# Performance work log

Hardware: AMD Instinct MI355X
Metric: run time of the kernel (lower is better)

The kernel has to match this reference:

```python
"""Hybrid YOCO-style decoder trunk: RWKV-7 time-mixing layers (self-decoder half) followed by
MoBA block-sparse attention layers (cross-decoder half) that all read ONE shared K/V produced
from the residual stream after the last RWKV-7 layer (including its FFN). Every sub-layer is a
pre-RMSNorm, adaLN-modulated (shift/scale/gate from a per-sequence conditioning vector c)
residual branch. Channel mixer: dense SwiGLU. Softmax attention is NoPE with per-head QK RMS-norm.

Inputs:  x (BATCH, SEQ, D_MODEL) float32, c (BATCH, D_MODEL) float32, plus parameters.
Output:  (BATCH, SEQ, D_MODEL).
"""
import jax, jax.numpy as jnp
from jax import lax

D_MODEL = 1024
BATCH = 4
SEQ = 8192
DEPTH = 2

N_A_LAYERS = max(1, DEPTH // 2)
N_B_LAYERS = DEPTH - N_A_LAYERS
HEAD_DIM = 64
N_HEADS_A = D_MODEL // HEAD_DIM
N_HEADS_B = D_MODEL // HEAD_DIM
DECAY_LORA = 64
AAA_LORA = 64
GATE_LORA = 160
N_SHIFT_MIX = 6
FFN_HIDDEN = -(-8 * D_MODEL // (3 * 256)) * 256
MOBA_BLOCK = 256
MOBA_TOPK = 3
Q_CHUNK = 16
NORM_EPS = 1e-6
GN_EPS = 64e-5
L2_EPS = 1e-12


def rms_norm(x, g):
    xf = x.astype(jnp.float32)
    y = xf * lax.rsqrt(jnp.mean(xf * xf, axis=-1, keepdims=True) + NORM_EPS)
    return (y * g.astype(jnp.float32)).astype(x.dtype)


def ada_params(c, w, b, n):
    m = jax.nn.silu(c) @ w + b
    return jnp.split(m[:, None, :], n, axis=-1)


def swiglu(h, w_gate, w_up, w_down):
    return (jax.nn.silu(h @ w_gate) * (h @ w_up)) @ w_down


def _rwkv7_step(S, inp):
    r, w, k, v, a, b = inp
    sa = jnp.einsum('bhij,bhj->bhi', S, a)
    S = S * w[:, :, None, :] + sa[..., None] * b[:, :, None, :] + v[..., None] * k[:, :, None, :]
    y = jnp.einsum('bhij,bhj->bhi', S, r)
    return S, y


def rwkv7_time_mix(h, mu, w_rkv, w0, w1, w2, a0, a1, a2, g1, g2, k_k, k_a, r_k, lnx_g, lnx_b, w_o):
    B, T, D = h.shape
    H, N = N_HEADS_A, HEAD_DIM
    heads = lambda z: z.reshape(B, T, H, N)
    h_prev = jnp.pad(h, ((0, 0), (1, 0), (0, 0)))[:, :-1]
    xs = h[None] + (h_prev - h)[None] * mu[:, None, None, :]
    r, k, v = jnp.einsum('sbtd,sde->sbte', xs[:3], w_rkv)
    xw, xa, xg = xs[3], xs[4], xs[5]
    w = -jax.nn.softplus(-(w0 + jnp.tanh(xw @ w1) @ w2)) - 0.5
    a = jax.nn.sigmoid(a0 + (xa @ a1) @ a2)
    g = jax.nn.sigmoid(xg @ g1) @ g2
    kk = heads(k * k_k).astype(jnp.float32)
    kk = kk / jnp.maximum(jnp.sqrt(jnp.sum(kk * kk, axis=-1, keepdims=True)), L2_EPS)
    k = k * (1 + (a - 1) * k_a)
    decay = jnp.exp(-jnp.exp(w.astype(jnp.float32)))
    tm = lambda z: heads(z).astype(jnp.float32).transpose(1, 0, 2, 3)
    kk_t = kk.transpose(1, 0, 2, 3)
    seqs = (tm(r), tm(decay), tm(k), tm(v), -kk_t, kk_t * tm(a))
    S0 = jnp.zeros((B, H, N, N), jnp.float32)
    _, y = lax.scan(_rwkv7_step, S0, seqs)
    y = y.transpose(1, 0, 2, 3)
    mean = jnp.mean(y, axis=-1, keepdims=True)
    var = jnp.mean(jnp.square(y - mean), axis=-1, keepdims=True)
    yn = ((y - mean) * lax.rsqrt(var + GN_EPS)).reshape(B, T, D)
    yn = (yn * lnx_g.astype(jnp.float32) + lnx_b.astype(jnp.float32)).astype(h.dtype)
    bonus = jnp.sum(heads(r) * heads(k) * r_k, axis=-1, keepdims=True) * heads(v)
    return ((yn + bonus.reshape(B, T, D)) * g) @ w_o


def shared_kv(x, c, kv_norm_g, kv_w_ada, kv_b_ada, kv_w_k, kv_w_v, k_norm_g):
    B, T, D = x.shape
    H, HD = N_HEADS_B, HEAD_DIM
    shift, scale = ada_params(c, kv_w_ada, kv_b_ada, 2)
    h = rms_norm(x, kv_norm_g) * (1 + scale) + shift
    k = rms_norm((h @ kv_w_k).reshape(B, T, H, HD), k_norm_g)
    v = (h @ kv_w_v).reshape(B, T, H, HD)
    nb = -(-T // MOBA_BLOCK)
    pad = nb * MOBA_BLOCK - T
    to_blocks = lambda z: jnp.pad(z, ((0, 0), (0, pad), (0, 0), (0, 0))).reshape(
        B, nb, MOBA_BLOCK, H, HD).transpose(0, 3, 1, 2, 4)
    kb, vb = to_blocks(k), to_blocks(v)
    kmean = jnp.mean(kb.astype(jnp.float32), axis=3).astype(kb.dtype)
    return kb, vb, kmean


def moba_attention(h, w_q, q_norm_g, kb, vb, kmean, w_o):
    B, T, D = h.shape
    H, HD = N_HEADS_B, HEAD_DIM
    nb = kb.shape[2]
    topk = min(MOBA_TOPK, nb)
    nc = T // Q_CHUNK
    sm_scale = HEAD_DIM ** -0.5
    q = rms_norm((h @ w_q).reshape(B, T, H, HD), q_norm_g)
    q_chunks = q.reshape(B, nc, Q_CHUNK, H, HD).transpose(1, 0, 3, 2, 4)
    bi = jnp.arange(B)[:, None, None, None]
    hi = jnp.arange(H)[None, :, None, None]
    slot = jnp.arange(topk)
    blocks = jnp.arange(nb)
    key_off = jnp.arange(MOBA_BLOCK)
    q_off = jnp.arange(Q_CHUNK)

    def chunk(args):
        qc, ci = args
        t0 = ci * Q_CHUNK
        blk = t0 // MOBA_BLOCK
        gate = jnp.einsum('bhqd,bhnd->bhqn', qc, kmean).astype(jnp.float32)
        gate = jnp.where(blocks < blk, gate, -jnp.inf)
        _, idx = lax.top_k(gate, topk)
        k_sel = kb[bi, hi, idx]
        v_sel = vb[bi, hi, idx]
        s_sel = jnp.einsum('bhqd,bhqskd->bhqsk', qc, k_sel).astype(jnp.float32) * sm_scale
        s_sel = jnp.where((slot < blk)[:, None], s_sel, -jnp.inf)
        k_own = lax.dynamic_index_in_dim(kb, blk, axis=2, keepdims=False)
        v_own = lax.dynamic_index_in_dim(vb, blk, axis=2, keepdims=False)
        s_own = jnp.einsum('bhqd,bhkd->bhqk', qc, k_own).astype(jnp.float32) * sm_scale
        causal = (blk * MOBA_BLOCK + key_off)[None, :] <= (t0 + q_off)[:, None]
        s_own = jnp.where(causal, s_own, -jnp.inf)
        s = jnp.concatenate([s_sel.reshape(B, H, Q_CHUNK, topk * MOBA_BLOCK), s_own], axis=-1)
        p = jax.nn.softmax(s, axis=-1).astype(vb.dtype)
        p_sel = p[..., :topk * MOBA_BLOCK].reshape(B, H, Q_CHUNK, topk, MOBA_BLOCK)
        p_own = p[..., topk * MOBA_BLOCK:]
        return (jnp.einsum('bhqsk,bhqskd->bhqd', p_sel, v_sel)
                + jnp.einsum('bhqk,bhkd->bhqd', p_own, v_own))

    o = lax.map(chunk, (q_chunks, jnp.arange(nc)))
    o = o.transpose(1, 0, 3, 2, 4).reshape(B, T, D)
    return o @ w_o


def setup_inputs(seed: int = 0) -> dict:
    key = jax.random.key(seed)
    ks = iter(jax.random.split(key, 40))
    f32 = jnp.float32
    D, F, NA, NBL, HD = D_MODEL, FFN_HIDDEN, N_A_LAYERS, N_B_LAYERS, HEAD_DIM
    nrm = lambda shape, s: jax.random.normal(next(ks), shape, f32) * s
    uni = lambda shape, lo, hi: jax.random.uniform(next(ks), shape, f32, lo, hi)
    return {
        "x": nrm((BATCH, SEQ, D), 1.0),
        "c": nrm((BATCH, D), 1.0),
        "norm_g": 1.0 + nrm((DEPTH, 2, D), 0.1),
        "w_ada": nrm((DEPTH, 2, D, 3 * D), 0.5 * D ** -0.5),
        "b_ada": nrm((DEPTH, 2, 3 * D), 0.02),
        "rw_mu": uni((NA, N_SHIFT_MIX, D), 0.0, 1.0),
        "rw_w_rkv": nrm((NA, 3, D, D), D ** -0.5),
        "rw_w0": uni((NA, D), -6.0, 0.0),
        "rw_w1": nrm((NA, D, DECAY_LORA), D ** -0.5),
        "rw_w2": nrm((NA, DECAY_LORA, D), 0.5 * DECAY_LORA ** -0.5),
        "rw_a0": nrm((NA, D), 0.5),
        "rw_a1": nrm((NA, D, AAA_LORA), D ** -0.5),
        "rw_a2": nrm((NA, AAA_LORA, D), AAA_LORA ** -0.5),
        "rw_g1": nrm((NA, D, GATE_LORA), D ** -0.5),
        "rw_g2": nrm((NA, GATE_LORA, D), GATE_LORA ** -0.5),
        "rw_k_k": 0.85 + nrm((NA, D), 0.1),
        "rw_k_a": 1.0 + nrm((NA, D), 0.1),
        "rw_r_k": nrm((NA, N_HEADS_A, HD), 0.1),
        "rw_lnx_g": 1.0 + nrm((NA, D), 0.1),
        "rw_lnx_b": nrm((NA, D), 0.02),
        "rw_w_o": nrm((NA, D, D), D ** -0.5),
        "ffn_w_gate": nrm((DEPTH, D, F), D ** -0.5),
        "ffn_w_up": nrm((DEPTH, D, F), D ** -0.5),
        "ffn_w_down": nrm((DEPTH, F, D), F ** -0.5),
        "kv_norm_g": 1.0 + nrm((D,), 0.1),
        "kv_w_ada": nrm((D, 2 * D), 0.5 * D ** -0.5),
        "kv_b_ada": nrm((2 * D,), 0.02),
        "kv_w_k": nrm((D, D), D ** -0.5),
        "kv_w_v": nrm((D, D), D ** -0.5),
        "k_norm_g": 1.0 + nrm((HD,), 0.1),
        "mb_w_q": nrm((NBL, D, D), D ** -0.5),
        "mb_q_norm_g": 1.0 + nrm((NBL, HD), 0.1),
        "mb_w_o": nrm((NBL, D, D), D ** -0.5),
    }


def reference(x, c, norm_g, w_ada, b_ada, rw_mu, rw_w_rkv, rw_w0, rw_w1, rw_w2, rw_a0, rw_a1, rw_a2,
              rw_g1, rw_g2, rw_k_k, rw_k_a, rw_r_k, rw_lnx_g, rw_lnx_b, rw_w_o,
              ffn_w_gate, ffn_w_up, ffn_w_down, kv_norm_g, kv_w_ada, kv_b_ada, kv_w_k, kv_w_v,
              k_norm_g, mb_w_q, mb_q_norm_g, mb_w_o):
    kb = vb = kmean = None
    for i in range(DEPTH):
        shift, scale, gate = ada_params(c, w_ada[i, 0], b_ada[i, 0], 3)
        h = rms_norm(x, norm_g[i, 0]) * (1 + scale) + shift
        if i < N_A_LAYERS:
            j = i
            mix = rwkv7_time_mix(h, rw_mu[j], rw_w_rkv[j], rw_w0[j], rw_w1[j], rw_w2[j],
                                 rw_a0[j], rw_a1[j], rw_a2[j], rw_g1[j], rw_g2[j],
                                 rw_k_k[j], rw_k_a[j], rw_r_k[j], rw_lnx_g[j], rw_lnx_b[j], rw_w_o[j])
        else:
            j = i - N_A_LAYERS
            mix = moba_attention(h, mb_w_q[j], mb_q_norm_g[j], kb, vb, kmean, mb_w_o[j])
        x = x + gate * mix
        shift, scale, gate = ada_params(c, w_ada[i, 1], b_ada[i, 1], 3)
        h = rms_norm(x, norm_g[i, 1]) * (1 + scale) + shift
        x = x + gate * swiglu(h, ffn_w_gate[i], ffn_w_up[i], ffn_w_down[i])
        if i == N_A_LAYERS - 1:
            kb, vb, kmean = shared_kv(x, c, kv_norm_g, kv_w_ada, kv_b_ada, kv_w_k, kv_w_v, k_norm_g)
    return x
```

## Files before the change

kernel.hip:

```cpp
#include <hip/hip_runtime.h>
#include <hip/hip_cooperative_groups.h>
#include <cstdio>
namespace cg = cooperative_groups;

typedef unsigned short u16;
typedef __attribute__((ext_vector_type(8))) short bf16x8;
typedef __attribute__((ext_vector_type(4))) float f32x4;

#ifndef SINGLE_LAUNCH
#define SINGLE_LAUNCH 1
#endif

constexpr int NT = 512;
constexpr int NWV = 8;
constexpr int DM = 1024, NB = 4, TT = 8192, MT = NB * TT, FF = 2816, NH = 16;
constexpr int MODLD = 14336;
constexpr size_t MiB = 1u << 20;
constexpr size_t M1 = 1048576;

constexpr size_t WT_RKV = 0;
constexpr size_t WT_W1 = WT_RKV + 3 * M1;
constexpr size_t WT_A1 = WT_W1 + 256 * 1024;
constexpr size_t WT_G1 = WT_A1 + 256 * 1024;
constexpr size_t WT_W2 = WT_G1 + 256 * 1024;
constexpr size_t WT_A2 = WT_W2 + 256 * 1024;
constexpr size_t WT_G2 = WT_A2 + 256 * 1024;
constexpr size_t WT_WO = WT_G2 + 256 * 1024;
constexpr size_t WT_GU = WT_WO + M1;
constexpr size_t WT_DN = WT_GU + 2 * 5632 * 1024;
constexpr size_t WT_KVK = WT_DN + 2 * 1024 * 2816;
constexpr size_t WT_KVV = WT_KVK + M1;
constexpr size_t WT_Q = WT_KVV + M1;
constexpr size_t WT_MBO = WT_Q + M1;
constexpr size_t WT_END = WT_MBO + M1;
static_assert(WT_END * 2 <= 52 * MiB, "wt region");
constexpr size_t OFF_MOD = 52 * MiB;
constexpr size_t OFF_CNT = OFF_MOD + 4 * MODLD * 4;
constexpr size_t OFF_KMEAN = OFF_CNT + 2048 * 4;
constexpr size_t OFF_LSE = 53 * MiB;
constexpr size_t OFF_SLOT0 = 64 * MiB;
#define SLOT(i) (OFF_SLOT0 + (size_t)(i) * 64 * MiB)
#define DSLOT(p, i) ((unsigned char*)(p).out + (size_t)(i) * 64 * MiB)

constexpr int STG_LD = 132;
constexpr int STG_BYTES = 128 * STG_LD * 4;
constexpr int SMEM_BYTES = 163840;

struct Params {
  const float* in[33];
  float* out;
  unsigned char* ws;
};

typedef __bf16 bf2v __attribute__((ext_vector_type(2)));
typedef float f2v __attribute__((ext_vector_type(2)));
__device__ __forceinline__ unsigned pack2(float a, float b) {
  f2v f = {a, b};
  bf2v r = __builtin_convertvector(f, bf2v);
  return __builtin_bit_cast(unsigned, r);
}
__device__ __forceinline__ u16 f2bf(float f) { return (u16)(pack2(f, 0.f) & 0xffffu); }
__device__ __forceinline__ float bf2f(u16 h) { return __uint_as_float(((unsigned)h) << 16); }
__device__ __forceinline__ float bflo(unsigned x) { return __uint_as_float(x << 16); }
__device__ __forceinline__ float bfhi(unsigned x) { return __uint_as_float(x & 0xffff0000u); }
__device__ __forceinline__ float frcp_(float x) { return __builtin_amdgcn_rcpf(x); }
__device__ __forceinline__ float sigmoidf_(float x) { return frcp_(1.f + __expf(-x)); }
__device__ __forceinline__ float siluf_(float x) { return x * frcp_(1.f + __expf(-x)); }
__device__ __forceinline__ float tanhf_(float x) { return 1.f - 2.f * frcp_(1.f + __expf(2.f * x)); }

template <int CTRL>
__device__ __forceinline__ float dppf(float x) {
  return __int_as_float(__builtin_amdgcn_update_dpp(0, __float_as_int(x), CTRL, 0xF, 0xF, true));
}
__device__ __forceinline__ float allreduce16(float x) {
  x += dppf<0xB1>(x);
  x += dppf<0x4E>(x);
  x += dppf<0x124>(x);
  x += dppf<0x128>(x);
  return x;
// ... 117 lines not shown
      } else {
        W = p.in[25]; bias = p.in[26]; ldw = 2048; nl0 = ncol0 - 12288;
      }
      float* sc = (float*)smem;
      float* red = (float*)(smem + 16384);
      const float* c = p.in[1];
      for (int i = tid; i < 4096; i += NT) sc[i] = siluf_(c[i]);
      __syncthreads();
      const int w = tid >> 6, lane = tid & 63;
      float a0 = 0, a1 = 0, a2 = 0, a3 = 0;
      const float* wp = W + (size_t)(w * 128) * ldw + nl0 + lane;
#pragma unroll 8
      for (int k = 0; k < 128; ++k) {
        float wv = wp[(size_t)k * ldw];
        int kk = w * 128 + k;
        a0 += sc[kk] * wv; a1 += sc[1024 + kk] * wv; a2 += sc[2048 + kk] * wv; a3 += sc[3072 + kk] * wv;
      }
      red[(w * 4 + 0) * 64 + lane] = a0; red[(w * 4 + 1) * 64 + lane] = a1;
      red[(w * 4 + 2) * 64 + lane] = a2; red[(w * 4 + 3) * 64 + lane] = a3;
      __syncthreads();
      if (tid < 256) {
        int b = tid >> 6;
        float s = 0.f;
#pragma unroll
        for (int ww = 0; ww < 8; ++ww) s += red[(ww * 4 + b) * 64 + lane];
        float* mod = (float*)(p.ws + OFF_MOD);
        mod[b * MODLD + ncol0 + lane] = s + bias[nl0 + lane];
      }
      __syncthreads();
    }
  }
}

__device__ __forceinline__ void phase_norm(const float* __restrict__ x, const float* __restrict__ g1, const float* __restrict__ mod,
                           int sh1, int sc1, u16* __restrict__ o1,
                           const float* __restrict__ g2, int sh2, int sc2, u16* __restrict__ o2) {
  const int lane = threadIdx.x & 63;
  const int gw = blockIdx.x * NWV + (threadIdx.x >> 6);
  const int nw = gridDim.x * NWV;
  for (int row = gw; row < MT; row += nw) {
    const float4* xp = (const float4*)(x + (size_t)row * DM);
    float4 v[4];
    float ss = 0.f;
#pragma unroll
    for (int i = 0; i < 4; ++i) {
      v[i] = xp[lane + 64 * i];
      ss += v[i].x * v[i].x + v[i].y * v[i].y + v[i].z * v[i].z + v[i].w * v[i].w;
    }
    ss = wave_sum(ss);
    const float rs = rsqrtf(ss * (1.f / DM) + 1e-6f);
    const int b = row >> 13;
    const float* mb = mod + (size_t)b * MODLD;
#pragma unroll
    for (int i = 0; i < 4; ++i) {
      const int c = (lane + 64 * i) * 4;
      float4 gg = *(const float4*)(g1 + c);
      float4 sh = *(const float4*)(mb + sh1 + c);
      float4 sc = *(const float4*)(mb + sc1 + c);
      uint2 o;
      o.x = pack2(v[i].x * rs * gg.x * (1.f + sc.x) + sh.x, v[i].y * rs * gg.y * (1.f + sc.y) + sh.y);
      o.y = pack2(v[i].z * rs * gg.z * (1.f + sc.z) + sh.z, v[i].w * rs * gg.w * (1.f + sc.w) + sh.w);
      *(uint2*)(o1 + (size_t)row * DM + c) = o;
      if (o2) {
        float4 gg2 = *(const float4*)(g2 + c);
        float4 sh_ = *(const float4*)(mb + sh2 + c);
        float4 sc_ = *(const float4*)(mb + sc2 + c);
        uint2 q;
        q.x = pack2(v[i].x * rs * gg2.x * (1.f + sc_.x) + sh_.x, v[i].y * rs * gg2.y * (1.f + sc_.y) + sh_.y);
        q.y = pack2(v[i].z * rs * gg2.z * (1.f + sc_.z) + sh_.z, v[i].w * rs * gg2.w * (1.f + sc_.w) + sh_.w);
        *(uint2*)(o2 + (size_t)row * DM + c) = q;
      }
    }
  }
}

__device__ __forceinline__ void phase_norm_xs(const Params& p) {
  const float* x = p.in[0];
  const float* g1 = p.in[2];
  const float* mod = (const float*)(p.ws + OFF_MOD);
// ... 63 lines not shown
      }
#pragma unroll
      for (int s6 = 0; s6 < 6; ++s6) {
        float o[8];
#pragma unroll
        for (int e = 0; e < 8; ++e) o[e] = h[e] + d[e] * muv[s6][ch][e];
        *(uint4*)((u16*)(p.ws + SLOT(s6)) + (size_t)row * DM + col) = pack8(o);
      }
    }
#pragma unroll
    for (int i = 0; i < 4; ++i) { v[i] = vn[i]; u[i] = un[i]; }
  }
}

enum { EPI_BF16 = 0, EPI_TANH, EPI_SIG, EPI_DECAY, EPI_AK, EPI_RESID, EPI_SWIGLU, EPI_HEADNORM, EPI_VT };
struct Epi {
  u16* o16; float* o32; const float* res; const float* gate; int ldo;
  const float* v0; const float* v1; const float* v2;
  u16* kbuf; u16* kkbuf; u16* abbuf;
};

constexpr int G_BK = 64, G_HALF = 128, G_HT = G_HALF * G_BK;

__device__ __forceinline__ int lds_byte(int r, int c) {
  int st = (r >> 4) * 2 + (c >> 5), rr = r & 15, cc = c & 31, ob = rr * 64 + cc * 2;
  return st * 1024 + (ob ^ (((ob >> 9) & 1) << 5));
}
__device__ __forceinline__ void stage_rc(int b, int& R, int& C) {
  int st = b / 1024, sb = b % 1024, swz = sb ^ (((sb >> 9) & 1) << 5);
  R = (st >> 1) * 16 + swz / 64; C = (st & 1) * 32 + (swz % 64) / 2;
}

#define IS(x) ((((EPISET) >> (x)) & 1) && epi == (x))
template <int EPISET, bool PF = false>
__device__ __forceinline__ void gemm_tile(const u16* __restrict__ A, const u16* __restrict__ Bt, const int K,
                                          const int brow, const int bcol, const int epi, const Epi& e, unsigned char* smem,
                                          const bool pf_first = true, const bool pf_next = false, const int nbrow = 0, const int nbcol = 0) {
  u16* shm = (u16*)smem;
#define SA(b, h) (shm + ((b) * 2 + (h)) * G_HT)
#define SB(b, h) (shm + (4 + (b) * 2 + (h)) * G_HT)
#define STAGE(P, BASE, br, kt) do { const char* _gb = (const char*)((BASE) + (long)(br) * K + (long)(kt) * G_BK); \
      __builtin_amdgcn_global_load_lds((const unsigned*)(_gb + (size_t)voff), \
        (__attribute__((address_space(3))) unsigned*)((char*)(P) + threadIdx.x * 16), 16, 0, 0); \
      __builtin_amdgcn_global_load_lds((const unsigned*)(_gb + (size_t)K * 128 + (size_t)voff), \
        (__attribute__((address_space(3))) unsigned*)((char*)(P) + threadIdx.x * 16 + 8192), 16, 0, 0); } while (0)
#define LDA(dst, b, h) for (int m = 0; m < 4; ++m) for (int k = 0; k < 2; ++k) \
    dst[m][k] = *reinterpret_cast<const bf16x8*>((char*)SA(b, h) + lds_byte(wr * 64 + m * 16 + fr, k * 32 + fq * 8))
#define LDB(dst, b, h) for (int n = 0; n < 2; ++n) for (int k = 0; k < 2; ++k) \
    dst[n][k] = *reinterpret_cast<const bf16x8*>((char*)SB(b, h) + lds_byte(wc * 32 + n * 16 + fr, k * 32 + fq * 8))
#define MMA(ai, bj, At_, Bt_) do { __builtin_amdgcn_s_setprio(1); \
    for (int m = 0; m < 4; ++m) for (int n = 0; n < 2; ++n) for (int k = 0; k < 2; ++k) \
      acc[ai][bj][m][n] = __builtin_amdgcn_mfma_f32_16x16x32_bf16(At_[m][k], Bt_[n][k], acc[ai][bj][m][n], 0, 0, 0); \
    __builtin_amdgcn_s_setprio(0); } while (0)
#define WAIT_V(n) asm volatile("s_waitcnt vmcnt(" #n ")" ::: "memory")
#define WAIT_L(n) asm volatile("s_waitcnt lgkmcnt(" #n ")" ::: "memory")
#define BAR __builtin_amdgcn_s_barrier()
#define SCHED __builtin_amdgcn_sched_barrier(0)
  const int tid = threadIdx.x;
  const int wid = tid >> 6, lane = tid & 63, wr = wid >> 2, wc = wid & 3, fr = lane & 15, fq = lane >> 4;
  f32x4 acc[2][2][4][2] = {};
  bf16x8 At[4][2], B0[2][2], B1[2][2];
  int nt = K / G_BK;
  asm volatile("" : "+s"(nt));
  unsigned voff;
  { int _r, _c; stage_rc(tid * 16, _r, _c); voff = (unsigned)(_r * K + _c) * 2u; }
  if (!PF || pf_first) {
    __syncthreads();
    STAGE(SB(0, 0), Bt, bcol, 0); STAGE(SA(0, 0), A, brow, 0);
    STAGE(SB(0, 1), Bt, bcol + G_HALF, 0); STAGE(SA(0, 1), A, brow + G_HALF, 0);
  } else {
    WAIT_L(0); BAR;
  }
  if (wr == 1) BAR;
  WAIT_V(4); BAR;
  STAGE(SB(1, 0), Bt, bcol, 1); STAGE(SA(1, 0), A, brow, 1); STAGE(SB(1, 1), Bt, bcol + G_HALF, 1);
  WAIT_V(6); BAR;
#pragma unroll 1
  for (int t = 0; t < nt - 2; t += 2) {
    LDB(B0, 0, 0); SCHED; LDA(At, 0, 0); STAGE(SA(1, 1), A, brow + G_HALF, t + 1);
    WAIT_L(8); BAR; WAIT_L(0); MMA(0, 0, At, B0); BAR; SCHED;
    LDB(B1, 0, 1); STAGE(SB(0, 0), Bt, bcol, t + 2);
    BAR; WAIT_L(0); MMA(0, 1, At, B1); BAR;
    LDA(At, 0, 1); STAGE(SA(0, 0), A, brow, t + 2);
    BAR; WAIT_L(0); MMA(1, 0, At, B0); BAR; SCHED;
    STAGE(SB(0, 1), Bt, bcol + G_HALF, t + 2);
    WAIT_V(6); BAR; MMA(1, 1, At, B1); BAR;
    LDB(B0, 1, 0); SCHED; LDA(At, 1, 0); STAGE(SA(0, 1), A, brow + G_HALF, t + 2);
    WAIT_L(8); BAR; WAIT_L(0); MMA(0, 0, At, B0); BAR; SCHED;
    LDB(B1, 1, 1); STAGE(SB(1, 0), Bt, bcol, t + 3);
    BAR; WAIT_L(0); MMA(0, 1, At, B1); BAR;
    LDA(At, 1, 1); STAGE(SA(1, 0), A, brow, t + 3);
    BAR; WAIT_L(0); MMA(1, 0, At, B0); BAR; SCHED;
    STAGE(SB(1, 1), Bt, bcol + G_HALF, t + 3);
    WAIT_V(6); BAR; MMA(1, 1, At, B1); BAR;
  }
  { LDB(B0, 0, 0); LDA(At, 0, 0); STAGE(SA(1, 1), A, brow + G_HALF, nt - 1);
    BAR; WAIT_L(0); MMA(0, 0, At, B0); BAR;
    LDB(B1, 0, 1); BAR; WAIT_L(0); MMA(0, 1, At, B1); BAR;
    LDA(At, 0, 1); WAIT_V(4); BAR; WAIT_L(0); MMA(1, 0, At, B0); MMA(1, 1, At, B1); BAR; }
  { LDB(B0, 1, 0); LDA(At, 1, 0); WAIT_V(2); BAR; WAIT_L(0); MMA(0, 0, At, B0); BAR;
    LDB(B1, 1, 1); WAIT_V(0); BAR; WAIT_L(0); MMA(0, 1, At, B1); BAR;
    LDA(At, 1, 1); BAR; WAIT_L(0); MMA(1, 0, At, B0); MMA(1, 1, At, B1); BAR; }
  if (wr == 0) BAR;

  int tid_e;
  asm volatile("v_mov_b32 %0, %1" : "=v"(tid_e) : "v"(tid));
  const int wid_e = tid_e >> 6, lane_e = tid_e & 63, wr_e = wid_e >> 2, wc_e = wid_e & 3, fr_e = lane_e & 15, fq_e = lane_e >> 4;
#pragma unroll
  for (int ai = 0; ai < 2; ++ai)
#pragma unroll
    for (int bj = 0; bj < 2; ++bj) {
      const bool lastq = PF && (ai * 2 + bj) == 3;
      float* stg = lastq ? (float*)(smem + 98304) : (float*)(smem + ((ai * 2 + bj) & 1) * STG_BYTES);
      const int LD = lastq ? 128 : STG_LD;
      if (IS(EPI_VT)) {
#pragma unroll
        for (int m = 0; m < 4; ++m)
#pragma unroll
          for (int n = 0; n < 2; ++n) {
            f32x4 a4 = acc[ai][bj][m][n];
            *(float4*)(stg + (wc_e * 32 + n * 16 + fr_e) * LD + wr_e * 64 + m * 16 + fq_e * 4) = make_float4(a4[0], a4[1], a4[2], a4[3]);
          }
      } else {
#pragma unroll
        for (int m = 0; m < 4; ++m)
#pragma unroll
          for (int n = 0; n < 2; ++n)
#pragma unroll
            for (int j = 0; j < 4; ++j)
              stg[(wr_e * 64 + m * 16 + fq_e * 4 + j) * LD + wc_e * 32 + n * 16 + fr_e] = acc[ai][bj][m][n][j];
      }
      __syncthreads();
      if (lastq && pf_next) {
        STAGE(SB(0, 0), Bt, nbcol, 0); STAGE(SA(0, 0), A, nbrow, 0);
        STAGE(SB(0, 1), Bt, nbcol + G_HALF, 0); STAGE(SA(0, 1), A, nbrow + G_HALF, 0);
      }
      const int r0 = brow + ai * 128, c0 = bcol + bj * 128;
      if (IS(EPI_SWIGLU)) {
#pragma unroll
        for (int i = 0; i < 2; ++i) {
          const int item = tid_e + NT * i;
          const int row = item >> 3, o0 = (item & 7) * 8;
          const int gc = (o0 >> 4) * 32 + (o0 & 15);
          const float* sp = stg + row * LD + gc;
          float4 g0 = *(const float4*)(sp), g1 = *(const float4*)(sp + 4);
          float4 u0 = *(const float4*)(sp + 16), u1 = *(const float4*)(sp + 20);
          float o[8] = {siluf_(g0.x) * u0.x, siluf_(g0.y) * u0.y, siluf_(g0.z) * u0.z, siluf_(g0.w) * u0.w,
                        siluf_(g1.x) * u1.x, siluf_(g1.y) * u1.y, siluf_(g1.z) * u1.z, siluf_(g1.w) * u1.w};
          *(uint4*)(e.o16 + (size_t)(r0 + row) * FF + (c0 >> 1) + o0) = pack8(o);
        }
      } else if (IS(EPI_VT)) {
#pragma unroll 1
        for (int i = 0; i < 4; ++i) {
          const int item = tid_e + NT * i;
          const int kg = item & 15, dl = item >> 4;
          const float* sp = stg + dl * LD + kg * 8;
          float4 a = *(const float4*)sp, b4 = *(const float4*)(sp + 4);
          float o[8] = {a.x, a.y, a.z, a.w, b4.x, b4.y, b4.z, b4.w};
          const int tok = r0 + kg * 8;
          const int b = tok >> 13, t = tok & (TT - 1), nblk = t >> 8, key = t & 255;
          const int col = c0 + dl, h = col >> 6, d = col & 63;
          *(uint4*)(e.o16 + ((size_t)(((b * 16 + h) * 32 + nblk) * 64 + d)) * 256 + key) = pack8(o);
        }
      } else {
#pragma unroll 1
        for (int i = 0; i < 4; ++i) {
          const int row = (tid_e >> 4) + 32 * i, cg = tid_e & 15;
          const float* sp = stg + row * LD + cg * 8;
          float4 a = *(const float4*)sp, b4 = *(const float4*)(sp + 4);
          float v[8] = {a.x, a.y, a.z, a.w, b4.x, b4.y, b4.z, b4.w};
          const int grow = r0 + row, gcol = c0 + cg * 8;
          if (IS(EPI_BF16) || IS(EPI_TANH) || IS(EPI_SIG)) {
#pragma unroll
            for (int q = 0; q < 8; ++q) {
              if (IS(EPI_TANH)) v[q] = tanhf_(v[q]);
              if (IS(EPI_SIG)) v[q] = sigmoidf_(v[q]);
            }
            *(uint4*)(e.o16 + (size_t)grow * e.ldo + gcol) = pack8(v);
          } else if (IS(EPI_DECAY)) {
            float4 w0a = *(const float4*)(e.v0 + gcol), w0b = *(const float4*)(e.v0 + gcol + 4);
            float w0[8] = {w0a.x, w0a.y, w0a.z, w0a.w, w0b.x, w0b.y, w0b.z, w0b.w};
            float o[8];
#pragma unroll
            for (int q = 0; q < 8; ++q) {
              o[q] = __expf(-0.60653066f * sigmoidf_(w0[q] + v[q]));
            }
            float* op = e.o32 + (size_t)grow * DM + gcol;
            *(float4*)op = make_float4(o[0], o[1], o[2], o[3]);
            *(float4*)(op + 4) = make_float4(o[4], o[5], o[6], o[7]);
          } else if (IS(EPI_AK)) {
            const size_t off = (size_t)grow * DM + gcol;
            float kv[8]; unpack8(*(const uint4*)(e.kbuf + off), kv);
            float4 t0 = *(const float4*)(e.v0 + gcol), t1 = *(const float4*)(e.v0 + gcol + 4);
            float a0[8] = {t0.x, t0.y, t0.z, t0.w, t1.x, t1.y, t1.z, t1.w};
            t0 = *(const float4*)(e.v1 + gcol); t1 = *(const float4*)(e.v1 + gcol + 4);
            float kkc[8] = {t0.x, t0.y, t0.z, t0.w, t1.x, t1.y, t1.z, t1.w};
            t0 = *(const float4*)(e.v2 + gcol); t1 = *(const float4*)(e.v2 + gcol + 4);
            float kac[8] = {t0.x, t0.y, t0.z, t0.w, t1.x, t1.y, t1.z, t1.w};
            float kkv[8], ss = 0.f;
#pragma unroll
            for (int q = 0; q < 8; ++q) { kkv[q] = kv[q] * kkc[q]; ss += kkv[q] * kkv[q]; }
            ss += __shfl_xor(ss, 1); ss += __shfl_xor(ss, 2); ss += __shfl_xor(ss, 4);
            const float inv = fminf(__builtin_amdgcn_rsqf(ss), 1e12f);
            float o1[8], o2[8], o3[8];
#pragma unroll
            for (int q = 0; q < 8; ++q) {
              const float aa = sigmoidf_(a0[q] + v[q]);
              const float kkn = kkv[q] * inv;
              o1[q] = kv[q] * (1.f + (aa - 1.f) * kac[q]);
              o2[q] = kkn;
              o3[q] = kkn * aa;
            }
            *(uint4*)(e.kbuf + off) = pack8(o1);
            *(uint4*)(e.kkbuf + off) = pack8(o2);
            *(uint4*)(e.abbuf + off) = pack8(o3);
          } else if (IS(EPI_RESID)) {
            const size_t off = (size_t)grow * DM + gcol;
            const float* gp = e.gate + (size_t)(grow >> 13) * MODLD + gcol;
            float4 r0v = *(const float4*)(e.res + off), r1v = *(const float4*)(e.res + off + 4);
            float4 g0 = *(const float4*)gp, g1 = *(const float4*)(gp + 4);
            *(float4*)(e.o32 + off) = make_float4(r0v.x + g0.x * v[0], r0v.y + g0.y * v[1], r0v.z + g0.z * v[2], r0v.w + g0.w * v[3]);
            *(float4*)(e.o32 + off + 4) = make_float4(r1v.x + g1.x * v[4], r1v.y + g1.y * v[5], r1v.z + g1.z * v[6], r1v.w + g1.w * v[7]);
          } else if (IS(EPI_HEADNORM)) {
            float ss = 0.f;
#pragma unroll
            for (int q = 0; q < 8; ++q) ss += v[q] * v[q];
            ss += __shfl_xor(ss, 1); ss += __shfl_xor(ss, 2); ss += __shfl_xor(ss, 4);
            const float rs = rsqrtf(ss * (1.f / 64.f) + 1e-6f);
            float4 t0 = *(const float4*)(e.v0 + (gcol & 63)), t1 = *(const float4*)(e.v0 + (gcol & 63) + 4);
            float gn[8] = {t0.x, t0.y, t0.z, t0.w, t1.x, t1.y, t1.z, t1.w};
#pragma unroll
            for (int q = 0; q < 8; ++q) v[q] = v[q] * rs * gn[q];
            *(uint4*)(e.o16 + (size_t)grow * DM + gcol) = pack8(v);
          }
        }
      }
    }
}

#undef SA
#undef SB
#undef STAGE
#undef LDA
#undef LDB
#undef MMA
#undef WAIT_V
#undef WAIT_L
#undef BAR
#undef SCHED

__device__ __forceinline__ int tile_remap(int i) {
  const int G = gridDim.x;
  const int b = i % G, r = i / G;
  const int per = G >> 3;
  return r * G + (b & 7) * per + (b >> 3);
}

typedef float v2f __attribute__((ext_vector_type(2)));
constexpr int SC_TC = 16;
constexpr int SC_BUF = 5 * SC_TC * 64 * 4 + SC_TC * 16 * 4;
struct ScanRegs { uint4 a, b; float4 d; uint2 v; };

__device__ __forceinline__ void phase_scan(const Params& p, unsigned char* smem) {
  if (blockIdx.x >= 256) return;
  const int sb = blockIdx.x, bh = sb & 63, rg = sb >> 6;
  const int b = bh >> 4, h = bh & 15;
  const size_t base = (size_t)b * TT * DM + h * 64;
  const u16* Rb = (const u16*)(p.ws + SLOT(6));
  const u16* Kb = (const u16*)DSLOT(p, 0);
  const u16* Vb = (const u16*)DSLOT(p, 1);
  const u16* KKb = (const u16*)(p.ws + SLOT(3));
  const u16* ABb = (const u16*)(p.ws + SLOT(4));
  const float* DECb = (const float*)(p.ws + SLOT(1));
  u16* Yb = (u16*)(p.ws + SLOT(0));
  if (threadIdx.x >= 256) {
    const int tid = threadIdx.x - 256;
    const int ls = (tid & 127) >> 3, lc8 = tid & 7, pair = tid >> 7;
    const u16* pa = (pair ? KKb : Rb) + base + (size_t)ls * DM + lc8 * 8;
    const u16* pb = (pair ? ABb : Kb) + base + (size_t)ls * DM + lc8 * 8;
    const float* pd = DECb + base + (size_t)(tid >> 4) * DM + (tid & 15) * 4;
    const u16* pv = Vb + base + (size_t)((tid & 63) >> 2) * DM + rg * 16 + (tid & 3) * 4;
    auto gload = [&](ScanRegs& R, int t0) {
// ... 488 lines not shown
  const u16* wt = (const u16*)p.ws;
  u16* lora = (u16*)(p.ws + SLOT(0));
  TILE_LOOP(384) {
    const int tile = _i;
    if (tile >= 384) continue;
    const int j = tile >> 7, mt = tile & 127;
    Epi e{};
    e.o16 = lora + (size_t)j * MT * 256; e.ldo = 256;
    const u16* A = (const u16*)(p.ws + SLOT(3 + j));
    const u16* B = wt + WT_W1 + (size_t)j * 256 * 1024;
    const int epi = (j == 0) ? EPI_TANH : (j == 1) ? EPI_BF16 : EPI_SIG;
    gemm_tile<EB(EPI_TANH) | EB(EPI_BF16) | EB(EPI_SIG)>(A, B, DM, mt * 256, 0, epi, e, smem);
  }
}

__device__ __forceinline__ void phase_lora2(const Params& p, unsigned char* smem) {
  const u16* wt = (const u16*)p.ws;
  const u16* lora = (const u16*)(p.ws + SLOT(0));
  TILE_LOOP(1536) {
    const int tile = tile_remap(_i);
    if (tile >= 1536) continue;
    const int which = tile >> 9, rem = tile & 511, mt = rem >> 2, nt = rem & 3;
    Epi e{};
    e.o32 = (float*)(p.ws + SLOT(1));
    e.v0 = (which == 0) ? p.in[7] : p.in[10]; e.v1 = p.in[15]; e.v2 = p.in[16];
    e.kbuf = (u16*)DSLOT(p, 0); e.kkbuf = (u16*)(p.ws + SLOT(3)); e.abbuf = (u16*)(p.ws + SLOT(4));
    e.o16 = (u16*)(p.ws + SLOT(5)); e.ldo = DM;
    const int epi = (which == 0) ? EPI_DECAY : (which == 1) ? EPI_AK : EPI_BF16;
    gemm_tile<EB(EPI_DECAY) | EB(EPI_AK) | EB(EPI_BF16)>(lora + (size_t)which * MT * 256, wt + WT_W2 + (size_t)which * 256 * 1024, 256,
                                                        mt * 256, nt * 256, epi, e, smem);
  }
}

__device__ __forceinline__ void phase_resid(const Params& p, const u16* A, int K, const u16* Bt, const float* res, float* out, int gate_off, unsigned char* smem) {
  const float* mod = (const float*)(p.ws + OFF_MOD);
  TILE_LOOP(512) {
    const int tile = tile_remap(_i);
    if (tile >= 512) continue;
    const int mt = tile >> 2, nt = tile & 3;
    Epi e{};
    e.o32 = out; e.res = res; e.gate = mod + gate_off;
    gemm_tile<EB(EPI_RESID)>(A, Bt, K, mt * 256, nt * 256, EPI_RESID, e, smem);
  }
}

__device__ __forceinline__ void ffn_up_coords(int i, int& mt2, int& nt2) {
  const int tile = tile_remap(i);
  const int st = tile >> 5, w = tile & 31;
  if (st < 80) { mt2 = (st / 5) * 8 + (w >> 2); nt2 = (st % 5) * 4 + (w & 3); }
  else { mt2 = (st - 80) * 16 + (w >> 1); nt2 = 20 + (w & 1); }
}
__device__ __forceinline__ void phase_ffn_up(const Params& p, const u16* A, const u16* Bt, u16* act, unsigned char* smem) {
  const int G = gridDim.x, total = 128 * 22;
  for (int i = blockIdx.x; i < total; i += G) {
    int mt2, nt2, mtn = 0, ntn = 0;
    ffn_up_coords(i, mt2, nt2);
    const bool has_next = (i + G) < total;
    if (has_next) ffn_up_coords(i + G, mtn, ntn);
    Epi e{};
    e.o16 = act;
    gemm_tile<EB(EPI_SWIGLU), true>(A, Bt, DM, mt2 * 256, nt2 * 256, EPI_SWIGLU, e, smem,
                                    i == (int)blockIdx.x, has_next, mtn * 256, ntn * 256);
  }
  __syncthreads();
}

__device__ __forceinline__ void phase_qkv(const Params& p, unsigned char* smem) {
  const u16* wt = (const u16*)p.ws;
  TILE_LOOP(1536) {
    const int tile = tile_remap(_i);
    if (tile >= 1536) continue;
    const int which = tile >> 9, rem = tile & 511, mt = rem >> 2, nt = rem & 3;
    Epi e{};
    e.o16 = (u16*)(p.ws + (which == 0 ? SLOT(1) : which == 1 ? SLOT(2) : SLOT(4)));
    e.v0 = (which == 0) ? p.in[29] : p.in[31];
    const u16* A = (const u16*)(p.ws + (which == 2 ? SLOT(3) : SLOT(0)));
    const u16* B = wt + WT_KVK + (size_t)which * M1;
    const int epi = (which == 1) ? EPI_VT : EPI_HEADNORM;
    gemm_tile<EB(EPI_HEADNORM) | EB(EPI_VT)>(A, B, DM, mt * 256, nt * 256, epi, e, smem);
  }
}

constexpr int NPHASES = 21;
#ifdef ONLY_PHASE
#define PEN(k) ((k) == ONLY_PHASE)
#else
#define PEN(k) true
#endif
#define RUN(k, call) if (ph0 <= (k) && (k) < ph1) { if (PEN(k)) { call; } if ((k) + 1 < ph1) grid.sync(); }

__global__ void __launch_bounds__(512, 2) mega(Params p, int ph0, int ph1) {
  __shared__ __attribute__((aligned(16))) unsigned char smem[SMEM_BYTES];
  cg::grid_group grid = cg::this_grid();
  const float* mod = (const float*)(p.ws + OFF_MOD);
  const u16* wt = (const u16*)p.ws;
  RUN(0, phase_prep(p, smem))
  RUN(1, phase_norm_xs(p))
  RUN(2, phase_rkv(p, smem))
  RUN(3, phase_lora1(p, smem))
  RUN(4, phase_lora2(p, smem))
  RUN(5, phase_scan(p, smem))
  RUN(6, phase_gn(p))
  RUN(7, phase_resid(p, (const u16*)(p.ws + SLOT(0)), DM, wt + WT_WO, p.in[0], (float*)(p.ws + SLOT(1)), 2048, smem))
  RUN(8, phase_norm((const float*)(p.ws + SLOT(1)), p.in[2] + 1024, mod, 3072, 3072 + 1024, (u16*)(p.ws + SLOT(3)), nullptr, 0, 0, nullptr))
  RUN(9, phase_ffn_up(p, (const u16*)(p.ws + SLOT(3)), wt + WT_GU, (u16*)(p.ws + SLOT(4)), smem))
  RUN(10, phase_resid(p, (const u16*)(p.ws + SLOT(4)), FF, wt + WT_DN, (const float*)(p.ws + SLOT(1)), p.out, 3072 + 2048, smem))
  RUN(11, phase_norm(p.out, p.in[24], mod, 12288, 12288 + 1024, (u16*)(p.ws + SLOT(0)), p.in[2] + 2048, 6144, 6144 + 1024, (u16*)(p.ws + SLOT(3))))
  RUN(12, phase_qkv(p, smem))
  RUN(13, phase_kmean(p))
  RUN(14, phase_gate(p))
  RUN(15, phase_attn<false>(p, smem))
  RUN(16, phase_attn<true>(p, smem))
  RUN(17, phase_resid(p, (const u16*)(p.ws + SLOT(4)), DM, wt + WT_MBO, p.out, p.out, 6144 + 2048, smem))
  RUN(18, phase_norm(p.out, p.in[2] + 3072, mod, 9216, 9216 + 1024, (u16*)(p.ws + SLOT(0)), nullptr, 0, 0, nullptr))
  RUN(19, phase_ffn_up(p, (const u16*)(p.ws + SLOT(0)), wt + WT_GU + (size_t)5632 * 1024, (u16*)(p.ws + SLOT(1)), smem))
  RUN(20, phase_resid(p, (const u16*)(p.ws + SLOT(1)), FF, wt + WT_DN + (size_t)1024 * 2816, p.out, p.out, 9216 + 2048, smem))
}

extern "C" void kernel_launch(void* const* d_in, const int* in_sizes, int n_in, void* d_out, int out_size,
                              void* d_ws, size_t ws_size, hipStream_t stream) {
  static int grid_blocks = 0;
  if (!grid_blocks) {
    int dev = 0, cus = 0, per_cu = 0;
    (void)hipGetDevice(&dev);
    (void)hipDeviceGetAttribute(&cus, hipDeviceAttributeMultiprocessorCount, dev);
    (void)hipOccupancyMaxActiveBlocksPerMultiprocessor(&per_cu, mega, NT, 0);
    if (per_cu < 1) per_cu = 1;
    grid_blocks = cus;
    if (grid_blocks > cus * per_cu) grid_blocks = cus * per_cu;
    grid_blocks &= ~7;
  }
  Params p{};
  for (int i = 0; i < 33; ++i) p.in[i] = (const float*)d_in[i];
  p.out = (float*)d_out;
  p.ws = (unsigned char*)d_ws;
#if SINGLE_LAUNCH
  int ph0 = 0, ph1 = NPHASES;
  void* args[] = {&p, &ph0, &ph1};
  hipError_t e = hipLaunchCooperativeKernel((void*)mega, dim3(grid_blocks), dim3(NT), args, 0, stream);
  if (e != hipSuccess) fprintf(stderr, "cooperative launch failed: %s (grid %d)\n", hipGetErrorString(e), grid_blocks);
#else
  for (int ph = 0; ph < NPHASES; ++ph) mega<<<grid_blocks, NT, 0, stream>>>(p, ph, ph + 1);
#endif
}
```

Baseline: 4.212 ms.

## Store intermediate residual stream in bf16 and drop cross-tile prefetch in GEMM

Intermediate residual-stream tensors between sub-layers are now written and read as bf16 instead of fp32. The residual epilogue and the norm phases gain a bf16 path, and the output buffer is reused as bf16 scratch, which cuts the memory traffic of those phases. The FFN-up GEMM's next-tile prefetch during the epilogue is removed and it goes back to the plain tile loop. Shared memory is shrunk to two staging buffers. Keeping the residual in bf16 adds rounding error to the residual sum, and dropping the prefetch may expose load latency between tiles.

```diff
diff --git a/kernel.hip b/kernel.hip
--- a/kernel.hip
+++ b/kernel.hip
@@ -44,7 +44,7 @@
 
 constexpr int STG_LD = 132;
 constexpr int STG_BYTES = 128 * STG_LD * 4;
-constexpr int SMEM_BYTES = 163840;
+constexpr int SMEM_BYTES = 2 * STG_BYTES + 256;
 
 struct Params {
   const float* in[33];
@@ -228,19 +228,20 @@
   }
 }
 
-__device__ __forceinline__ void phase_norm(const float* __restrict__ x, const float* __restrict__ g1, const float* __restrict__ mod,
+__device__ __forceinline__ void phase_norm(const u16* __restrict__ x, const float* __restrict__ g1, const float* __restrict__ mod,
                            int sh1, int sc1, u16* __restrict__ o1,
                            const float* __restrict__ g2, int sh2, int sc2, u16* __restrict__ o2) {
   const int lane = threadIdx.x & 63;
   const int gw = blockIdx.x * NWV + (threadIdx.x >> 6);
   const int nw = gridDim.x * NWV;
   for (int row = gw; row < MT; row += nw) {
-    const float4* xp = (const float4*)(x + (size_t)row * DM);
+    const uint2* xp = (const uint2*)(x + (size_t)row * DM);
     float4 v[4];
     float ss = 0.f;
 #pragma unroll
     for (int i = 0; i < 4; ++i) {
-      v[i] = xp[lane + 64 * i];
+      const uint2 t = xp[lane + 64 * i];
+      v[i] = make_float4(bflo(t.x), bfhi(t.x), bflo(t.y), bfhi(t.y));
       ss += v[i].x * v[i].x + v[i].y * v[i].y + v[i].z * v[i].z + v[i].w * v[i].w;
     }
     ss = wave_sum(ss);
@@ -370,10 +371,9 @@
 }
 
 #define IS(x) ((((EPISET) >> (x)) & 1) && epi == (x))
-template <int EPISET, bool PF = false>
+template <int EPISET>
 __device__ __forceinline__ void gemm_tile(const u16* __restrict__ A, const u16* __restrict__ Bt, const int K,
-                                          const int brow, const int bcol, const int epi, const Epi& e, unsigned char* smem,
-                                          const bool pf_first = true, const bool pf_next = false, const int nbrow = 0, const int nbcol = 0) {
+                                          const int brow, const int bcol, const int epi, const Epi& e, unsigned char* smem) {
   u16* shm = (u16*)smem;
 #define SA(b, h) (shm + ((b) * 2 + (h)) * G_HT)
 #define SB(b, h) (shm + (4 + (b) * 2 + (h)) * G_HT)
@@ -402,13 +402,9 @@
   asm volatile("" : "+s"(nt));
   unsigned voff;
   { int _r, _c; stage_rc(tid * 16, _r, _c); voff = (unsigned)(_r * K + _c) * 2u; }
-  if (!PF || pf_first) {
-    __syncthreads();
-    STAGE(SB(0, 0), Bt, bcol, 0); STAGE(SA(0, 0), A, brow, 0);
-    STAGE(SB(0, 1), Bt, bcol + G_HALF, 0); STAGE(SA(0, 1), A, brow + G_HALF, 0);
-  } else {
-    WAIT_L(0); BAR;
-  }
+  __syncthreads();
+  STAGE(SB(0, 0), Bt, bcol, 0); STAGE(SA(0, 0), A, brow, 0);
+  STAGE(SB(0, 1), Bt, bcol + G_HALF, 0); STAGE(SA(0, 1), A, brow + G_HALF, 0);
   if (wr == 1) BAR;
   WAIT_V(4); BAR;
   STAGE(SB(1, 0), Bt, bcol, 1); STAGE(SA(1, 0), A, brow, 1); STAGE(SB(1, 1), Bt, bcol + G_HALF, 1);
@@ -440,6 +436,16 @@
     LDB(B1, 1, 1); WAIT_V(0); BAR; WAIT_L(0); MMA(0, 1, At, B1); BAR;
     LDA(At, 1, 1); BAR; WAIT_L(0); MMA(1, 0, At, B0); MMA(1, 1, At, B1); BAR; }
   if (wr == 0) BAR;
+#undef SA
+#undef SB
+#undef STAGE
+#undef LDA
+#undef LDB
+#undef MMA
+#undef WAIT_V
+#undef WAIT_L
+#undef BAR
+#undef SCHED
 
   int tid_e;
   asm volatile("v_mov_b32 %0, %1" : "=v"(tid_e) : "v"(tid));
@@ -448,16 +454,14 @@
   for (int ai = 0; ai < 2; ++ai)
 #pragma unroll
     for (int bj = 0; bj < 2; ++bj) {
-      const bool lastq = PF && (ai * 2 + bj) == 3;
-      float* stg = lastq ? (float*)(smem + 98304) : (float*)(smem + ((ai * 2 + bj) & 1) * STG_BYTES);
-      const int LD = lastq ? 128 : STG_LD;
+      float* stg = (float*)(smem + ((ai * 2 + bj) & 1) * STG_BYTES);
       if (IS(EPI_VT)) {
 #pragma unroll
         for (int m = 0; m < 4; ++m)
 #pragma unroll
           for (int n = 0; n < 2; ++n) {
             f32x4 a4 = acc[ai][bj][m][n];
-            *(float4*)(stg + (wc_e * 32 + n * 16 + fr_e) * LD + wr_e * 64 + m * 16 + fq_e * 4) = make_float4(a4[0], a4[1], a4[2], a4[3]);
+            *(float4*)(stg + (wc_e * 32 + n * 16 + fr_e) * STG_LD + wr_e * 64 + m * 16 + fq_e * 4) = make_float4(a4[0], a4[1], a4[2], a4[3]);
           }
       } else {
 #pragma unroll
@@ -466,13 +470,9 @@
           for (int n = 0; n < 2; ++n)
 #pragma unroll
             for (int j = 0; j < 4; ++j)
-              stg[(wr_e * 64 + m * 16 + fq_e * 4 + j) * LD + wc_e * 32 + n * 16 + fr_e] = acc[ai][bj][m][n][j];
+              stg[(wr_e * 64 + m * 16 + fq_e * 4 + j) * STG_LD + wc_e * 32 + n * 16 + fr_e] = acc[ai][bj][m][n][j];
       }
       __syncthreads();
-      if (lastq && pf_next) {
-        STAGE(SB(0, 0), Bt, nbcol, 0); STAGE(SA(0, 0), A, nbrow, 0);
-        STAGE(SB(0, 1), Bt, nbcol + G_HALF, 0); STAGE(SA(0, 1), A, nbrow + G_HALF, 0);
-      }
       const int r0 = brow + ai * 128, c0 = bcol + bj * 128;
       if (IS(EPI_SWIGLU)) {
 #pragma unroll
@@ -480,7 +480,7 @@
           const int item = tid_e + NT * i;
           const int row = item >> 3, o0 = (item & 7) * 8;
           const int gc = (o0 >> 4) * 32 + (o0 & 15);
-          const float* sp = stg + row * LD + gc;
+          const float* sp = stg + row * STG_LD + gc;
           float4 g0 = *(const float4*)(sp), g1 = *(const float4*)(sp + 4);
           float4 u0 = *(const float4*)(sp + 16), u1 = *(const float4*)(sp + 20);
           float o[8] = {siluf_(g0.x) * u0.x, siluf_(g0.y) * u0.y, siluf_(g0.z) * u0.z, siluf_(g0.w) * u0.w,
@@ -492,7 +492,7 @@
         for (int i = 0; i < 4; ++i) {
           const int item = tid_e + NT * i;
           const int kg = item & 15, dl = item >> 4;
-          const float* sp = stg + dl * LD + kg * 8;
+          const float* sp = stg + dl * STG_LD + kg * 8;
           float4 a = *(const float4*)sp, b4 = *(const float4*)(sp + 4);
           float o[8] = {a.x, a.y, a.z, a.w, b4.x, b4.y, b4.z, b4.w};
           const int tok = r0 + kg * 8;
@@ -504,7 +504,7 @@
 #pragma unroll 1
         for (int i = 0; i < 4; ++i) {
           const int row = (tid_e >> 4) + 32 * i, cg = tid_e & 15;
-          const float* sp = stg + row * LD + cg * 8;
+          const float* sp = stg + row * STG_LD + cg * 8;
           float4 a = *(const float4*)sp, b4 = *(const float4*)(sp + 4);
           float v[8] = {a.x, a.y, a.z, a.w, b4.x, b4.y, b4.z, b4.w};
           const int grow = r0 + row, gcol = c0 + cg * 8;
@@ -555,10 +555,24 @@
           } else if (IS(EPI_RESID)) {
             const size_t off = (size_t)grow * DM + gcol;
             const float* gp = e.gate + (size_t)(grow >> 13) * MODLD + gcol;
-            float4 r0v = *(const float4*)(e.res + off), r1v = *(const float4*)(e.res + off + 4);
+            float rv[8];
+            if (e.res) {
+              float4 r0v = *(const float4*)(e.res + off), r1v = *(const float4*)(e.res + off + 4);
+              rv[0] = r0v.x; rv[1] = r0v.y; rv[2] = r0v.z; rv[3] = r0v.w; rv[4] = r1v.x; rv[5] = r1v.y; rv[6] = r1v.z; rv[7] = r1v.w;
+            } else {
+              unpack8(*(const uint4*)(e.kbuf + off), rv);
+            }
             float4 g0 = *(const float4*)gp, g1 = *(const float4*)(gp + 4);
-            *(float4*)(e.o32 + off) = make_float4(r0v.x + g0.x * v[0], r0v.y + g0.y * v[1], r0v.z + g0.z * v[2], r0v.w + g0.w * v[3]);
-            *(float4*)(e.o32 + off + 4) = make_float4(r1v.x + g1.x * v[4], r1v.y + g1.y * v[5], r1v.z + g1.z * v[6], r1v.w + g1.w * v[7]);
+            const float gg[8] = {g0.x, g0.y, g0.z, g0.w, g1.x, g1.y, g1.z, g1.w};
+            float o[8];
+#pragma unroll
+            for (int q = 0; q < 8; ++q) o[q] = rv[q] + gg[q] * v[q];
+            if (e.o32) {
+              *(float4*)(e.o32 + off) = make_float4(o[0], o[1], o[2], o[3]);
+              *(float4*)(e.o32 + off + 4) = make_float4(o[4], o[5], o[6], o[7]);
+            } else {
+              *(uint4*)(e.o16 + off) = pack8(o);
+            }
           } else if (IS(EPI_HEADNORM)) {
             float ss = 0.f;
 #pragma unroll
@@ -575,17 +589,6 @@
       }
     }
 }
-
-#undef SA
-#undef SB
-#undef STAGE
-#undef LDA
-#undef LDB
-#undef MMA
-#undef WAIT_V
-#undef WAIT_L
-#undef BAR
-#undef SCHED
 
 __device__ __forceinline__ int tile_remap(int i) {
   const int G = gridDim.x;
@@ -1140,37 +1143,31 @@
   }
 }
 
-__device__ __forceinline__ void phase_resid(const Params& p, const u16* A, int K, const u16* Bt, const float* res, float* out, int gate_off, unsigned char* smem) {
+__device__ __forceinline__ void phase_resid(const Params& p, const u16* A, int K, const u16* Bt, const float* res32, const u16* res16,
+                                            float* out32, u16* out16, int gate_off, unsigned char* smem) {
   const float* mod = (const float*)(p.ws + OFF_MOD);
   TILE_LOOP(512) {
     const int tile = tile_remap(_i);
     if (tile >= 512) continue;
     const int mt = tile >> 2, nt = tile & 3;
     Epi e{};
-    e.o32 = out; e.res = res; e.gate = mod + gate_off;
+    e.o32 = out32; e.o16 = out16; e.res = res32; e.kbuf = (u16*)res16; e.gate = mod + gate_off;
     gemm_tile<EB(EPI_RESID)>(A, Bt, K, mt * 256, nt * 256, EPI_RESID, e, smem);
   }
 }
 
-__device__ __forceinline__ void ffn_up_coords(int i, int& mt2, int& nt2) {
-  const int tile = tile_remap(i);
-  const int st = tile >> 5, w = tile & 31;
-  if (st < 80) { mt2 = (st / 5) * 8 + (w >> 2); nt2 = (st % 5) * 4 + (w & 3); }
-  else { mt2 = (st - 80) * 16 + (w >> 1); nt2 = 20 + (w & 1); }
-}
 __device__ __forceinline__ void phase_ffn_up(const Params& p, const u16* A, const u16* Bt, u16* act, unsigned char* smem) {
-  const int G = gridDim.x, total = 128 * 22;
-  for (int i = blockIdx.x; i < total; i += G) {
-    int mt2, nt2, mtn = 0, ntn = 0;
-    ffn_up_coords(i, mt2, nt2);
-    const bool has_next = (i + G) < total;
-    if (has_next) ffn_up_coords(i + G, mtn, ntn);
+  TILE_LOOP(128 * 22) {
+    const int tile = tile_remap(_i);
+    if (tile >= 128 * 22) continue;
+    const int st = tile >> 5, w = tile & 31;
+    int mt2, nt2;
+    if (st < 80) { mt2 = (st / 5) * 8 + (w >> 2); nt2 = (st % 5) * 4 + (w & 3); }
+    else { mt2 = (st - 80) * 16 + (w >> 1); nt2 = 20 + (w & 1); }
     Epi e{};
     e.o16 = act;
-    gemm_tile<EB(EPI_SWIGLU), true>(A, Bt, DM, mt2 * 256, nt2 * 256, EPI_SWIGLU, e, smem,
-                                    i == (int)blockIdx.x, has_next, mtn * 256, ntn * 256);
-  }
-  __syncthreads();
+    gemm_tile<EB(EPI_SWIGLU)>(A, Bt, DM, mt2 * 256, nt2 * 256, EPI_SWIGLU, e, smem);
+  }
 }
 
 __device__ __forceinline__ void phase_qkv(const Params& p, unsigned char* smem) {
@@ -1209,20 +1206,20 @@
   RUN(4, phase_lora2(p, smem))
   RUN(5, phase_scan(p, smem))
   RUN(6, phase_gn(p))
-  RUN(7, phase_resid(p, (const u16*)(p.ws + SLOT(0)), DM, wt + WT_WO, p.in[0], (float*)(p.ws + SLOT(1)), 2048, smem))
-  RUN(8, phase_norm((const float*)(p.ws + SLOT(1)), p.in[2] + 1024, mod, 3072, 3072 + 1024, (u16*)(p.ws + SLOT(3)), nullptr, 0, 0, nullptr))
+  RUN(7, phase_resid(p, (const u16*)(p.ws + SLOT(0)), DM, wt + WT_WO, p.in[0], nullptr, nullptr, (u16*)(p.ws + SLOT(1)), 2048, smem))
+  RUN(8, phase_norm((const u16*)(p.ws + SLOT(1)), p.in[2] + 1024, mod, 3072, 3072 + 1024, (u16*)(p.ws + SLOT(3)), nullptr, 0, 0, nullptr))
   RUN(9, phase_ffn_up(p, (const u16*)(p.ws + SLOT(3)), wt + WT_GU, (u16*)(p.ws + SLOT(4)), smem))
-  RUN(10, phase_resid(p, (const u16*)(p.ws + SLOT(4)), FF, wt + WT_DN, (const float*)(p.ws + SLOT(1)), p.out, 3072 + 2048, smem))
-  RUN(11, phase_norm(p.out, p.in[24], mod, 12288, 12288 + 1024, (u16*)(p.ws + SLOT(0)), p.in[2] + 2048, 6144, 6144 + 1024, (u16*)(p.ws + SLOT(3))))
+  RUN(10, phase_resid(p, (const u16*)(p.ws + SLOT(4)), FF, wt + WT_DN, nullptr, (const u16*)(p.ws + SLOT(1)), nullptr, (u16*)DSLOT(p, 0), 3072 + 2048, smem))
+  RUN(11, phase_norm((const u16*)DSLOT(p, 0), p.in[24], mod, 12288, 12288 + 1024, (u16*)(p.ws + SLOT(0)), p.in[2] + 2048, 6144, 6144 + 1024, (u16*)(p.ws + SLOT(3))))
   RUN(12, phase_qkv(p, smem))
   RUN(13, phase_kmean(p))
   RUN(14, phase_gate(p))
   RUN(15, phase_attn<false>(p, smem))
   RUN(16, phase_attn<true>(p, smem))
-  RUN(17, phase_resid(p, (const u16*)(p.ws + SLOT(4)), DM, wt + WT_MBO, p.out, p.out, 6144 + 2048, smem))
-  RUN(18, phase_norm(p.out, p.in[2] + 3072, mod, 9216, 9216 + 1024, (u16*)(p.ws + SLOT(0)), nullptr, 0, 0, nullptr))
+  RUN(17, phase_resid(p, (const u16*)(p.ws + SLOT(4)), DM, wt + WT_MBO, nullptr, (const u16*)DSLOT(p, 0), nullptr, (u16*)(p.ws + SLOT(5)), 6144 + 2048, smem))
+  RUN(18, phase_norm((const u16*)(p.ws + SLOT(5)), p.in[2] + 3072, mod, 9216, 9216 + 1024, (u16*)(p.ws + SLOT(0)), nullptr, 0, 0, nullptr))
   RUN(19, phase_ffn_up(p, (const u16*)(p.ws + SLOT(0)), wt + WT_GU + (size_t)5632 * 1024, (u16*)(p.ws + SLOT(1)), smem))
-  RUN(20, phase_resid(p, (const u16*)(p.ws + SLOT(1)), FF, wt + WT_DN + (size_t)1024 * 2816, p.out, p.out, 9216 + 2048, smem))
+  RUN(20, phase_resid(p, (const u16*)(p.ws + SLOT(1)), FF, wt + WT_DN + (size_t)1024 * 2816, nullptr, (const u16*)(p.ws + SLOT(5)), p.out, nullptr, 9216 + 2048, smem))
 }
 
 extern "C" void kernel_launch(void* const* d_in, const int* in_sizes, int n_in, void* d_out, int out_size,
```

Result: faster. 4.127 ms, median of 2 (-2.0%).
